# Optimization experiments

Measured on AMD Instinct MI355X. Metric: run time of the kernel, lower is better.

The kernel has to match this reference:

```python
"""One inference step of a 1-layer hybrid streaming encoder trunk (chunk-causal, CHUNK = 64).

Layer (sandwich RMSNorm around every sub-layer):
  h = x
  h += 0.5 * post1(SwiGLU_1(pre1(h)))                     # macaron half-step FFN
  u  = pre_m(h); z = u @ w_in                              # ONE combined input projection
  z -> [q | k | v | x_in | B | C | gate_att | gate_conv]
  A: chunk-band attention: every frame attends to its own chunk and the previous 8 chunks,
     learned per-head bias indexed by clipped relative distance (no rotary / absolute pos)
  B: short gated conv: B * causal_depthwise_conv3(C * x_in)
  m  = sigmoid(gate_att) * (A @ w_att_out) + sigmoid(gate_conv) * (B @ w_conv_out)
  h += post_m(m @ w_out)                                   # ONE output projection
  h += 0.5 * post2(SwiGLU_2(pre2(h)))                     # macaron half-step FFN
  h += post_ple(sigmoid(h @ w_ple_gate) * (p[l] @ w_ple_proj))   # per-layer input embedding

Inputs:
  x_prompt (BATCH, SEQ, D_MODEL), x_sample (DEC_BATCH, DEC_SEQ, D_MODEL)
  cache_k, cache_v (DEPTH, DEC_BATCH, min(512, PAST_LEN), N_HEADS, HEAD_DIM): newest K/V rows
  cache_conv (DEPTH, DEC_BATCH, CONV_WIDTH-1, D_CONV): last 2 conv-input rows (C * x_in)
  p_prompt (DEPTH, BATCH, SEQ, 256), p_sample (DEPTH, DEC_BATCH, DEC_SEQ, 256), weights.
Output tuple:
  y_prompt (BATCH, SEQ, D_MODEL), y_sample (DEC_BATCH, DEC_SEQ, D_MODEL),
  new_k_prompt, new_v_prompt (DEPTH, BATCH, min(512, SEQ), N_HEADS, HEAD_DIM)   last readable rows
  new_conv_prompt (DEPTH, BATCH, CONV_WIDTH-1, D_CONV)
  new_k_sample, new_v_sample (DEPTH, DEC_BATCH, DEC_SEQ, N_HEADS, HEAD_DIM)     new rows to append
  new_conv_sample (DEPTH, DEC_BATCH, CONV_WIDTH-1, D_CONV)                       updated conv buffer
"""
import functools
import jax, jax.numpy as jnp
from jax import lax

D_MODEL = 1024
BATCH = 8
SEQ = 8192
DEPTH = 1
DEC_BATCH = 32
DEC_SEQ = 16
PAST_LEN = 2048

CHUNK = 64
LEFT_CHUNKS = 8
ATT_WINDOW = LEFT_CHUNKS * CHUNK
BAND = (LEFT_CHUNKS + 1) * CHUNK
N_HEADS = 8
HEAD_DIM = 64
D_ATT = N_HEADS * HEAD_DIM
D_CONV = D_MODEL // 2
CONV_WIDTH = 3
MAX_REL = 128
D_FF = 2816
D_PLE = 256
N_NORMS = 7
EPS = 1e-6
NEG_INF = -1e30
SPLITS = (D_ATT, 2 * D_ATT, 3 * D_ATT, 3 * D_ATT + D_CONV, 3 * D_ATT + 2 * D_CONV,
          3 * D_ATT + 3 * D_CONV, 3 * D_ATT + 3 * D_CONV + D_MODEL)
D_IN = 3 * D_ATT + 3 * D_CONV + 2 * D_MODEL


def rmsnorm(x, g):
    xf = x.astype(jnp.float32)
    y = xf * lax.rsqrt(jnp.mean(xf * xf, axis=-1, keepdims=True) + EPS) * g.astype(jnp.float32)
    return y.astype(x.dtype)


def swiglu(x, w_gate, w_up, w_down):
    return (jax.nn.silu(x @ w_gate) * (x @ w_up)) @ w_down


def rel_bias_lookup(table, d):
    idx = jnp.clip(d, -MAX_REL, MAX_REL) + MAX_REL
    return table[:, idx].astype(jnp.float32)


def chunk_band_attention(q, k, v, table):
    S = q.shape[1]
    nc = S // CHUNK
    n = jnp.arange(BAND)
    i = jnp.arange(CHUNK)
    bias = rel_bias_lookup(table, i[:, None] + ATT_WINDOW - n[None, :])
    c = jnp.arange(nc)
    valid = (c[:, None] * CHUNK - ATT_WINDOW + n[None, :]) >= 0
    scale = HEAD_DIM ** -0.5
    pad = ((ATT_WINDOW, 0), (0, 0), (0, 0))

    def one_seq(args):
        qs, ks, vs = args
        kp = jnp.pad(ks, pad).reshape(nc + LEFT_CHUNKS, CHUNK, N_HEADS, HEAD_DIM)
        vp = jnp.pad(vs, pad).reshape(nc + LEFT_CHUNKS, CHUNK, N_HEADS, HEAD_DIM)
        kb = jnp.concatenate([kp[j:j + nc] for j in range(LEFT_CHUNKS + 1)], axis=1)
        vb = jnp.concatenate([vp[j:j + nc] for j in range(LEFT_CHUNKS + 1)], axis=1)
        qc = qs.reshape(nc, CHUNK, N_HEADS, HEAD_DIM)
        s = jnp.einsum('cqhd,ckhd->chqk', qc, kb).astype(jnp.float32) * scale + bias[None]
        s = jnp.where(valid[:, None, None, :], s, NEG_INF)
        p = jax.nn.softmax(s, axis=-1).astype(vs.dtype)
        o = jnp.einsum('chqk,ckhd->cqhd', p, vb)
        return o.reshape(S, D_ATT)

    return lax.map(one_seq, (q, k, v))


def cached_band_attention(q, k, v, k_cache, v_cache, table):
    Lc = k_cache.shape[1]
    T = q.shape[1]
    kk = jnp.concatenate([k_cache.astype(k.dtype), k], axis=1)
    vv = jnp.concatenate([v_cache.astype(v.dtype), v], axis=1)
    d = (Lc + jnp.arange(T))[:, None] - jnp.arange(Lc + T)[None, :]
    bias = rel_bias_lookup(table, d)
    s = jnp.einsum('bqhd,bkhd->bhqk', q, kk).astype(jnp.float32) * (HEAD_DIM ** -0.5) + bias[None]
    p = jax.nn.softmax(s, axis=-1).astype(vv.dtype)
    o = jnp.einsum('bhqk,bkhd->bqhd', p, vv)
    return o.reshape(q.shape[0], T, D_ATT)


def short_conv(s, prefix, w):
    T = s.shape[1]
    sf = jnp.concatenate([prefix.astype(s.dtype), s], axis=1)
    y = sum(sf[:, j:j + T] * w[j] for j in range(CONV_WIDTH))
    return y, sf[:, -(CONV_WIDTH - 1):]


def layer_forward(h, p_l, conv_prefix, attend, norm_g, w1_gate, w1_up, w1_down, w_in, conv_w,
                  w_att_out, w_conv_out, w_out, w2_gate, w2_up, w2_down, w_ple_gate, w_ple_proj):
    Bn, T, _ = h.shape
    h = h + 0.5 * rmsnorm(swiglu(rmsnorm(h, norm_g[0]), w1_gate, w1_up, w1_down), norm_g[1])
    u = rmsnorm(h, norm_g[2])
    z = u @ w_in
    q, k, v, x_in, b_gate, c_gate, g_att, g_conv = jnp.split(z, SPLITS, axis=-1)
    q = q.reshape(Bn, T, N_HEADS, HEAD_DIM)
    k = k.reshape(Bn, T, N_HEADS, HEAD_DIM)
    v = v.reshape(Bn, T, N_HEADS, HEAD_DIM)
    o_att = attend(q, k, v)
    conv_y, conv_state = short_conv(c_gate * x_in, conv_prefix, conv_w)
    y_conv = b_gate * conv_y
    m = jax.nn.sigmoid(g_att) * (o_att @ w_att_out) + jax.nn.sigmoid(g_conv) * (y_conv @ w_conv_out)
    h = h + rmsnorm(m @ w_out, norm_g[3])
    h = h + 0.5 * rmsnorm(swiglu(rmsnorm(h, norm_g[4]), w2_gate, w2_up, w2_down), norm_g[5])
    h = h + rmsnorm(jax.nn.sigmoid(h @ w_ple_gate) * (p_l @ w_ple_proj), norm_g[6])
    return h, k, v, conv_state


def setup_inputs(seed: int = 0) -> dict:
    key = jax.random.key(seed)
    ks = jax.random.split(key, 24)
    f32 = jnp.float32
    att_cache = min(ATT_WINDOW, PAST_LEN)

    def w(k, shape, fan_in):
        return jax.random.normal(k, shape, f32) * (fan_in ** -0.5)

    return {
        "x_prompt": jax.random.normal(ks[0], (BATCH, SEQ, D_MODEL), f32),
        "x_sample": jax.random.normal(ks[1], (DEC_BATCH, DEC_SEQ, D_MODEL), f32),
        "cache_k": jax.random.normal(ks[2], (DEPTH, DEC_BATCH, att_cache, N_HEADS, HEAD_DIM), f32),
        "cache_v": jax.random.normal(ks[3], (DEPTH, DEC_BATCH, att_cache, N_HEADS, HEAD_DIM), f32),
        "cache_conv": jax.random.normal(ks[4], (DEPTH, DEC_BATCH, CONV_WIDTH - 1, D_CONV), f32),
        "p_prompt": jax.random.normal(ks[5], (DEPTH, BATCH, SEQ, D_PLE), f32),
        "p_sample": jax.random.normal(ks[6], (DEPTH, DEC_BATCH, DEC_SEQ, D_PLE), f32),
        "norm_g": 1.0 + 0.05 * jax.random.normal(ks[7], (DEPTH, N_NORMS, D_MODEL), f32),
        "w1_gate": w(ks[8], (DEPTH, D_MODEL, D_FF), D_MODEL),
        "w1_up": w(ks[9], (DEPTH, D_MODEL, D_FF), D_MODEL),
        "w1_down": w(ks[10], (DEPTH, D_FF, D_MODEL), D_FF),
        "w_in": w(ks[11], (DEPTH, D_MODEL, D_IN), D_MODEL),
        "conv_w": w(ks[12], (DEPTH, CONV_WIDTH, D_CONV), CONV_WIDTH),
        "rel_bias": 0.2 * jax.random.normal(ks[13], (DEPTH, N_HEADS, 2 * MAX_REL + 1), f32),
        "w_att_out": w(ks[14], (DEPTH, D_ATT, D_MODEL), D_ATT),
        "w_conv_out": w(ks[15], (DEPTH, D_CONV, D_MODEL), D_CONV),
        "w_out": w(ks[16], (DEPTH, D_MODEL, D_MODEL), D_MODEL),
        "w2_gate": w(ks[17], (DEPTH, D_MODEL, D_FF), D_MODEL),
        "w2_up": w(ks[18], (DEPTH, D_MODEL, D_FF), D_MODEL),
        "w2_down": w(ks[19], (DEPTH, D_FF, D_MODEL), D_FF),
        "w_ple_gate": w(ks[20], (DEPTH, D_MODEL, D_MODEL), D_MODEL),
        "w_ple_proj": w(ks[21], (DEPTH, D_PLE, D_MODEL), D_PLE),
    }


def reference(x_prompt, x_sample, cache_k, cache_v, cache_conv, p_prompt, p_sample, norm_g,
              w1_gate, w1_up, w1_down, w_in, conv_w, rel_bias, w_att_out, w_conv_out, w_out,
              w2_gate, w2_up, w2_down, w_ple_gate, w_ple_proj):
    hp, hs = x_prompt, x_sample
    kp_l, vp_l, cp_l, ks_l, vs_l, cs_l = [], [], [], [], [], []
    for l in range(DEPTH):
        weights = (norm_g[l], w1_gate[l], w1_up[l], w1_down[l], w_in[l], conv_w[l],
                   w_att_out[l], w_conv_out[l], w_out[l], w2_gate[l], w2_up[l], w2_down[l],
                   w_ple_gate[l], w_ple_proj[l])
        attend_p = functools.partial(chunk_band_attention, table=rel_bias[l])
        prefix_p = jnp.zeros((hp.shape[0], CONV_WIDTH - 1, D_CONV), hp.dtype)
        hp, k_p, v_p, c_p = layer_forward(hp, p_prompt[l], prefix_p, attend_p, *weights)
        keep = min(ATT_WINDOW, k_p.shape[1])
        kp_l.append(k_p[:, -keep:])
        vp_l.append(v_p[:, -keep:])
        cp_l.append(c_p)
        attend_s = functools.partial(cached_band_attention, k_cache=cache_k[l], v_cache=cache_v[l],
                                     table=rel_bias[l])
        hs, k_s, v_s, c_s = layer_forward(hs, p_sample[l], cache_conv[l], attend_s, *weights)
        ks_l.append(k_s)
        vs_l.append(v_s)
        cs_l.append(c_s)
    return (hp, hs, jnp.stack(kp_l), jnp.stack(vp_l), jnp.stack(cp_l),
            jnp.stack(ks_l), jnp.stack(vs_l), jnp.stack(cs_l))
```

## Files before the change

### kernel.hip

```cpp
#include <hip/hip_runtime.h>
#include <hip/hip_cooperative_groups.h>
#include <cstdio>
#include <cstdint>
namespace cg = cooperative_groups;

#define LAS __attribute__((address_space(3)))
typedef unsigned short bf16_t;
typedef short bf16x8 __attribute__((ext_vector_type(8)));
typedef short s16x4 __attribute__((ext_vector_type(4)));
typedef float f32x4 __attribute__((ext_vector_type(4)));
typedef float f32x16 __attribute__((ext_vector_type(16)));
typedef unsigned u32x4 __attribute__((ext_vector_type(4)));
typedef unsigned u32x2 __attribute__((ext_vector_type(2)));

constexpr int MP = 65536, MS = 512, MT = MP + MS;
constexpr int D = 1024, FF = 2816, DIN = 5120, DA = 512, DPLE = 256;
constexpr int SEQ = 8192, NB = 8, SB = 32, ST = 16, SKV = 576;
constexpr int KROWS = MP + SB * SKV;
constexpr float EPS = 1e-6f;

constexpr size_t O_Y = 0;
constexpr size_t O_KP = (size_t)MT * D;
constexpr size_t O_VP = O_KP + (size_t)NB * 512 * 512;
constexpr size_t O_CP = O_VP + (size_t)NB * 512 * 512;
constexpr size_t O_KS = O_CP + (size_t)NB * 2 * 512;
constexpr size_t O_VS = O_KS + (size_t)SB * ST * 512;
constexpr size_t O_CS = O_VS + (size_t)SB * ST * 512;
constexpr size_t O_END = O_CS + (size_t)SB * 2 * 512;

constexpr size_t WS_W1GU = 0;
constexpr size_t WS_W1D  = WS_W1GU + (size_t)2 * FF * D * 2;
constexpr size_t WS_WIN  = WS_W1D + (size_t)D * FF * 2;
constexpr size_t WS_WAO  = WS_WIN + (size_t)DIN * D * 2;
constexpr size_t WS_WCO  = WS_WAO + (size_t)D * DA * 2;
constexpr size_t WS_WOUT = WS_WCO + (size_t)D * DA * 2;
constexpr size_t WS_W2GU = WS_WOUT + (size_t)D * D * 2;
constexpr size_t WS_W2D  = WS_W2GU + (size_t)2 * FF * D * 2;
constexpr size_t WS_WPG  = WS_W2D + (size_t)D * FF * 2;
constexpr size_t WS_WPP  = WS_WPG + (size_t)D * D * 2;
constexpr size_t WS_PB   = WS_WPP + (size_t)D * DPLE * 2;
constexpr size_t WS_AN   = WS_PB + (size_t)MT * DPLE * 2;
constexpr size_t WS_F    = WS_AN + (size_t)MT * D * 2;
constexpr size_t WS_BIG  = WS_F + (size_t)MT * D * 2;
constexpr size_t WS_ACT  = WS_BIG;
constexpr size_t WS_Q    = WS_BIG;
constexpr size_t WS_K    = WS_Q + (size_t)MT * 512 * 2;
constexpr size_t WS_VT   = WS_K + (size_t)KROWS * 512 * 2;
constexpr size_t WS_VTS  = WS_VT + (size_t)NB * 512 * SEQ * 2;
constexpr size_t WS_S    = WS_VTS + (size_t)SB * 512 * SKV * 2;
constexpr size_t WS_BG   = WS_S + (size_t)MT * 512 * 2;
constexpr size_t WS_SA   = WS_BG + (size_t)MT * 512 * 2;
constexpr size_t WS_SC   = WS_SA + (size_t)MT * D * 2;
constexpr size_t WS_END  = WS_SC + (size_t)MT * D * 2;
constexpr size_t WS_MM   = WS_Q;
constexpr size_t WS_ATT  = WS_F;
constexpr size_t WS_YC   = WS_F + (size_t)MT * 512 * 2;
static_assert(WS_ACT + (size_t)MT * FF * 2 <= WS_END, "act overlay");
static_assert(WS_MM + (size_t)MT * D * 2 <= WS_S, "mm overlay");
constexpr size_t WS_CTL = WS_END, CTL_WORDS_BYTES = 32768, SS_BYTES = (size_t)2 * MT * 4, CTL_BYTES = CTL_WORDS_BYTES + SS_BYTES;
constexpr size_t WS_SS = WS_CTL + CTL_WORDS_BYTES;
constexpr size_t WS_FS = WS_CTL + CTL_BYTES, FS_ONE = (size_t)MS * D * 4;
constexpr size_t WS_RS = WS_FS + 11 * FS_ONE;
constexpr size_t WS_X = WS_RS + (size_t)3 * MT * 4;
constexpr size_t WS_TOTAL = WS_X + (size_t)4 * 258 * 4 * 256 * 4;
static_assert(WS_TOTAL <= ((size_t)1 << 30), "workspace");

constexpr int LDS_BYTES = 131072 + 1024 + 4096 + 1024;

__device__ __forceinline__ unsigned cvt_pk_bf16(float lo, float hi) { unsigned r; asm volatile("v_cvt_pk_bf16_f32 %0, %1, %2" : "=v"(r) : "v"(lo), "v"(hi)); return r; }
__device__ __forceinline__ float bf_lo(unsigned u) { return __builtin_bit_cast(float, u << 16); }
__device__ __forceinline__ float bf_hi(unsigned u) { return __builtin_bit_cast(float, u & 0xffff0000u); }
__device__ __forceinline__ float sigmoidf_(float x) { return __builtin_amdgcn_rcpf(1.f + __expf(-x)); }
__device__ __forceinline__ int tid_now() { int t = threadIdx.x; asm volatile("" : "+v"(t)); return t; }
__device__ __forceinline__ float wave_sum(float v) {
#pragma unroll
    for (int o = 32; o >= 1; o >>= 1) v += __shfl_xor(v, o);
    return v;
}

namespace pg8 {
constexpr int BM = 256, BK = 64, HALF = 128, HTB = HALF * BK * 2, STAGE_BYTES = 8 * HTB, NXCD = 8, WGM = 4;
__host__ __device__ __forceinline__ int lds_byte(int r, int c) { const int st = (r >> 4) * 2 + (c >> 5), rr = r & 15, cc = c & 31, ob = rr * 64 + cc * 2; return st * 1024 + (ob ^ (((ob >> 9) & 1) << 5)); }
__host__ __device__ __forceinline__ void stage_rc(int b, int& R, int& C) { const int st = b / 1024, sb = b % 1024, swz = sb ^ (((sb >> 9) & 1) << 5); R = (st >> 1) * 16 + swz / 64; C = (st & 1) * 32 + (swz % 64) / 2; }
__host__ __device__ __forceinline__ int perm32(int rho) { const int n = rho >> 4, i = rho & 15; return 8 * (i >> 2) + 4 * n + (i & 3); }

struct Unit { int pm, pn; };
struct Gemm { const bf16_t* A; const bf16_t* Bt; int K, ld; };

struct StaticOrder {
    int nM, nN, nwg, G, c;
    __host__ __device__ void init(int M, int N, int G_, int c_) { nM = M / BM; nN = N / BM; nwg = nM * nN; G = G_; c = c_; }
    __host__ __device__ bool next(int i, Unit& u) const {
        const long L = (long)i * G + c; if (L >= nwg) return false;
        int wgid = (int)L; { const int q = nwg / NXCD, r = nwg % NXCD, xcd = wgid % NXCD, off = wgid / NXCD; wgid = (xcd < r ? xcd * (q + 1) : r * (q + 1) + (xcd - r) * q) + off; }
        const int nig = WGM * nN, gid = wgid / nig, fm = gid * WGM, gsz = (nM - fm) < WGM ? (nM - fm) : WGM;
        u.pm = fm + ((wgid % nig) % gsz); u.pn = (wgid % nig) / gsz; return true;
    }
};

template <class Epi, class Sched>
__device__ __forceinline__ void gemm_phase(LAS unsigned char* lds, const Gemm g, const Sched& S, const Epi& E) {
    int tid_ = threadIdx.x; asm volatile("" : "+v"(tid_));
    const int tid = tid_, wid = __builtin_amdgcn_readfirstlane(tid >> 6), lane = tid & 63, wr = wid >> 2, wc = wid & 3, fr = lane & 15, fq = lane >> 4;
    const int K = g.K, ld = g.ld, nt = K / BK;
    unsigned voffA[2], voffB[2];
#pragma unroll
    for (int i = 0; i < 2; ++i) { int R, C; stage_rc(tid * 16 + i * 8192, R, C); const int Rb = (R & ~31) + perm32(R & 31);
        voffA[i] = (unsigned)(R * ld + C) * 2u; voffB[i] = (unsigned)(Rb * ld + C) * 2u; }
    const size_t kstep = (size_t)(BK * 2);
    const size_t hstep = (size_t)HALF * ld * 2;
    const size_t tstep = 2 * hstep;
    const unsigned ldsw = (unsigned)wid * 1024u;
    const int aoff = lds_byte(wr * 64 + fr, fq * 8), boff = lds_byte(wc * 32 + fr, fq * 8);
#define PG8_SA(b, h) (((b) * 2 + (h)) * HTB)
#define PG8_SB(b, h) ((4 + (b) * 2 + (h)) * HTB)
#define PG8_STAGE(bufoff, gbase, voff) do { _Pragma("unroll") for (int _i = 0; _i < 2; ++_i) \
        __builtin_amdgcn_global_load_lds((const unsigned*)((const char*)(gbase) + (voff)[_i]), (LAS unsigned*)(lds + (bufoff) + ldsw + _i * 8192), 16, 0, 0); } while (0)
#define PG8_LDA(dst, b, h) do { _Pragma("unroll") for (int m = 0; m < 4; ++m) _Pragma("unroll") for (int k = 0; k < 2; ++k) dst[m][k] = *(const LAS bf16x8*)(lds + PG8_SA(b, h) + aoff + m * 2048 + k * 1024); } while (0)
#define PG8_LDB(dst, b, h) do { _Pragma("unroll") for (int n = 0; n < 2; ++n) _Pragma("unroll") for (int k = 0; k < 2; ++k) dst[n][k] = *(const LAS bf16x8*)(lds + PG8_SB(b, h) + boff + n * 2048 + k * 1024); } while (0)
#define PG8_MMA(ai, bj, At, Bt) do { __builtin_amdgcn_s_setprio(1); _Pragma("unroll") for (int m = 0; m < 4; ++m) _Pragma("unroll") for (int n = 0; n < 2; ++n) _Pragma("unroll") for (int k = 0; k < 2; ++k) \
        acc[ai][bj][m][n] = __builtin_amdgcn_mfma_f32_16x16x32_bf16(Bt[n][k], At[m][k], acc[ai][bj][m][n], 0, 0, 0); __builtin_amdgcn_s_setprio(0); } while (0)
#define PG8_WAIT_V(n) asm volatile("s_waitcnt vmcnt(" #n ")" ::: "memory")
#define PG8_WAIT_L(n) asm volatile("s_waitcnt lgkmcnt(" #n ")" ::: "memory")
#define PG8_BAR __builtin_amdgcn_s_barrier()
#define PG8_SCHED __builtin_amdgcn_sched_barrier(0)
    Unit cur, nxt; int ui = 0;
    if (!S.next(0, cur)) return;
    f32x4 acc[2][2][4][2];
#pragma unroll
    for (int a = 0; a < 2; ++a)
#pragma unroll
        for (int b = 0; b < 2; ++b)
#pragma unroll
            for (int m = 0; m < 4; ++m)
#pragma unroll
                for (int n = 0; n < 2; ++n) acc[a][b][m][n] = (f32x4){0.f, 0.f, 0.f, 0.f};
    bf16x8 At[4][2], B0[2][2], B1[2][2];
    const char* cA = (const char*)g.A + (size_t)cur.pm * tstep; const char* cB = (const char*)g.Bt + (size_t)cur.pn * tstep;
    PG8_STAGE(PG8_SB(0, 0), cB, voffB); PG8_STAGE(PG8_SB(0, 1), cB + hstep, voffB); PG8_STAGE(PG8_SA(0, 0), cA, voffA); PG8_STAGE(PG8_SA(0, 1), cA + hstep, voffA);
    if (wr == 1) PG8_BAR;
    PG8_WAIT_V(2); PG8_BAR;
    PG8_STAGE(PG8_SB(1, 0), cB + kstep, voffB); PG8_STAGE(PG8_SA(1, 0), cA + kstep, voffA); PG8_STAGE(PG8_SB(1, 1), cB + hstep + kstep, voffB);
    PG8_WAIT_V(6); PG8_BAR;
    for (;;) {
        const bool has_next = S.next(ui + 1, nxt);
        const char* nA = has_next ? (const char*)g.A + (size_t)nxt.pm * tstep : cA; const char* nB = has_next ? (const char*)g.Bt + (size_t)nxt.pn * tstep : cB;
        for (int t = 0; t < nt; t += 2) {
            const bool last = (t == nt - 2);
            const char* a1 = cA + (size_t)(t + 1) * kstep;
            const char* a2 = last ? nA : cA + (size_t)(t + 2) * kstep; const char* b2 = last ? nB : cB + (size_t)(t + 2) * kstep;
            const char* a3 = a2 + kstep; const char* b3 = b2 + kstep;
            PG8_LDB(B0, 0, 0); PG8_LDB(B1, 0, 1); PG8_SCHED; PG8_LDA(At, 0, 0); PG8_STAGE(PG8_SA(1, 1), a1 + hstep, voffA);
            PG8_WAIT_V(8); PG8_WAIT_L(0); PG8_BAR; PG8_MMA(0, 0, At, B0); PG8_MMA(0, 1, At, B1); PG8_BAR; PG8_SCHED;
            PG8_LDA(At, 0, 1); PG8_STAGE(PG8_SB(0, 0), b2, voffB); PG8_STAGE(PG8_SB(0, 1), b2 + hstep, voffB); PG8_STAGE(PG8_SA(0, 0), a2, voffA);
            PG8_WAIT_V(8); PG8_WAIT_L(0); PG8_BAR; PG8_MMA(1, 0, At, B0); PG8_MMA(1, 1, At, B1); PG8_BAR; PG8_SCHED;
            PG8_LDB(B0, 1, 0); PG8_LDB(B1, 1, 1); PG8_SCHED; PG8_LDA(At, 1, 0); PG8_STAGE(PG8_SA(0, 1), a2 + hstep, voffA);
            PG8_WAIT_V(8); PG8_WAIT_L(0); PG8_BAR; PG8_MMA(0, 0, At, B0); PG8_MMA(0, 1, At, B1); PG8_BAR; PG8_SCHED;
            PG8_LDA(At, 1, 1); PG8_STAGE(PG8_SB(1, 0), b3, voffB); PG8_STAGE(PG8_SB(1, 1), b3 + hstep, voffB); PG8_STAGE(PG8_SA(1, 0), a3, voffA);
            PG8_WAIT_V(8); PG8_WAIT_L(0); PG8_BAR; PG8_MMA(1, 0, At, B0); PG8_MMA(1, 1, At, B1); PG8_BAR; PG8_SCHED;
        }
        if (wr == 0) PG8_BAR;
        E(acc, cur, wr, wc, fr, fq);
        if (!has_next) break;
#pragma unroll
        for (int a = 0; a < 2; ++a)
#pragma unroll
            for (int b = 0; b < 2; ++b)
#pragma unroll
                for (int m = 0; m < 4; ++m)
#pragma unroll
                    for (int n = 0; n < 2; ++n) acc[a][b][m][n] = (f32x4){0.f, 0.f, 0.f, 0.f};
        cur = nxt; cA = nA; cB = nB; ++ui;
        if (wr == 1) PG8_BAR;
    }
    PG8_WAIT_V(0);
    PG8_BAR;
#undef PG8_SA
#undef PG8_SB
#undef PG8_STAGE
#undef PG8_LDA
#undef PG8_LDB
#undef PG8_MMA
#undef PG8_WAIT_V
#undef PG8_WAIT_L
#undef PG8_BAR
#undef PG8_SCHED
}

typedef f32x4 Acc[2][2][4][2];
struct OneUnit { int pm, pn; bool valid;
    __device__ __forceinline__ bool next(int i, Unit& u) const { if (i != 0 || !valid) return false; u.pm = pm; u.pn = pn; return true; } };

__device__ __forceinline__ u32x4 pack8(const f32x4 a, const f32x4 b) {
    u32x4 w; w.x = cvt_pk_bf16(a[0], a[1]); w.y = cvt_pk_bf16(a[2], a[3]); w.z = cvt_pk_bf16(b[0], b[1]); w.w = cvt_pk_bf16(b[2], b[3]); return w;
}
__device__ __forceinline__ void unpack8(const u32x4 w, f32x4& a, f32x4& b) {
    a = (f32x4){bf_lo(w.x), bf_hi(w.x), bf_lo(w.y), bf_hi(w.y)}; b = (f32x4){bf_lo(w.z), bf_hi(w.z), bf_lo(w.w), bf_hi(w.w)};
}

template <int MODE> struct EpiStd {
    bf16_t* O; const bf16_t* G; int ldc;
    __device__ __forceinline__ void operator()(const Acc& acc, const Unit& u, int wr, int wc, int fr, int fq) const {
        const int row0 = u.pm * BM + wr * 64 + fr, col0 = u.pn * BM + wc * 32 + 8 * fq;
#pragma unroll
        for (int ai = 0; ai < 2; ++ai)
#pragma unroll
            for (int m = 0; m < 4; ++m) {
                const size_t ro = (size_t)(row0 + ai * HALF + m * 16) * ldc + col0;
#pragma unroll
                for (int bj = 0; bj < 2; ++bj) {
                    f32x4 v0 = acc[ai][bj][m][0], v1 = acc[ai][bj][m][1];
                    if (MODE == 1 || MODE == 2) { f32x4 g0, g1; unpack8(*(const u32x4*)(G + ro + bj * HALF), g0, g1); v0 = v0 * g0; v1 = v1 * g1; }
                    if (MODE == 2) { f32x4 o0, o1; unpack8(*(const u32x4*)(O + ro + bj * HALF), o0, o1); v0 = v0 + o0; v1 = v1 + o1; }
                    if (MODE == 3) { f32x4 o0, o1; unpack8(*(const u32x4*)(O + ro + bj * HALF), o0, o1);
#pragma unroll
                        for (int i = 0; i < 4; ++i) { v0[i] = sigmoidf_(v0[i]) * o0[i]; v1[i] = sigmoidf_(v1[i]) * o1[i]; } }
                    *(u32x4*)(O + ro + bj * HALF) = pack8(v0, v1);
                }
            }
    }
};

struct EpiPartialG {
    float* FS; const bf16_t* G;
    __device__ __forceinline__ void operator()(const Acc& acc, const Unit& u, int wr, int wc, int fr, int fq) const {
        const int rl0 = (u.pm - MP / BM) * BM + wr * 64 + fr, col0 = u.pn * BM + wc * 32 + 8 * fq;
#pragma unroll
        for (int ai = 0; ai < 2; ++ai)
#pragma unroll
            for (int m = 0; m < 4; ++m) {
                const int rl = rl0 + ai * HALF + m * 16;
                float* p = FS + (size_t)rl * D + col0; const bf16_t* gp = G + (size_t)(MP + rl) * D + col0;
#pragma unroll
                for (int bj = 0; bj < 2; ++bj) { f32x4 g0, g1; unpack8(*(const u32x4*)(gp + bj * HALF), g0, g1);
                    *(f32x4*)(p + bj * HALF) = acc[ai][bj][m][0] * g0; *(f32x4*)(p + bj * HALF + 4) = acc[ai][bj][m][1] * g1; }
            }
    }
};

struct EpiPartial {
    float* FS;
    __device__ __forceinline__ void operator()(const Acc& acc, const Unit& u, int wr, int wc, int fr, int fq) const {
        const int row0 = (u.pm - MP / BM) * BM + wr * 64 + fr, col0 = u.pn * BM + wc * 32 + 8 * fq;
#pragma unroll
        for (int ai = 0; ai < 2; ++ai)
#pragma unroll
            for (int m = 0; m < 4; ++m) {
                float* p = FS + (size_t)(row0 + ai * HALF + m * 16) * D + col0;
#pragma unroll
                for (int bj = 0; bj < 2; ++bj) { *(f32x4*)(p + bj * HALF) = acc[ai][bj][m][0]; *(f32x4*)(p + bj * HALF + 4) = acc[ai][bj][m][1]; }
            }
    }
};

struct EpiGateUp {
    bf16_t* O; const float* rs; const float* ss;
    __device__ __forceinline__ void operator()(const Acc& acc, const Unit& u, int wr, int wc, int fr, int fq) const {
        const int row0 = u.pm * BM + wr * 64 + fr, col0 = u.pn * HALF + wc * 32 + 8 * fq;
#pragma unroll
        for (int ai = 0; ai < 2; ++ai)
#pragma unroll
            for (int m = 0; m < 4; ++m) {
                f32x4 v0, v1; const int rrow = row0 + ai * HALF + m * 16; const float rr = (ss != nullptr && u.pm < MP / BM) ? __builtin_amdgcn_rsqf(ss[rrow] * (1.f / D) + EPS) : rs[rrow];
#pragma unroll
                for (int i = 0; i < 4; ++i) { const float g0 = acc[ai][0][m][0][i] * rr, g1 = acc[ai][0][m][1][i] * rr;
                    v0[i] = g0 * sigmoidf_(g0) * (acc[ai][1][m][0][i] * rr); v1[i] = g1 * sigmoidf_(g1) * (acc[ai][1][m][1][i] * rr); }
                *(u32x4*)(O + (size_t)(row0 + ai * HALF + m * 16) * FF + col0) = pack8(v0, v1);
            }
    }
};

struct EpiWin {
    bf16_t *Q, *Kb, *Vt, *Vts, *Sb, *Bg, *SA, *SC; float* out; const float* rstd_; const float* ss;
    __device__ __forceinline__ float rstd_of(int r) const { return r < MP ? __builtin_amdgcn_rsqf(ss[r] * (1.f / D) + EPS) : rstd_[r]; }
    __device__ __forceinline__ void operator()(const Acc& acc, const Unit& u, int wr, int wc, int fr, int fq) const {
        const int pn = u.pn, pm = u.pm;
        const int row0 = pm * BM + wr * 64 + fr, cl0 = wc * 32 + 8 * fq;
        const bool samp = pm >= MP / BM;
        if (pn < 2 || pn >= 10) {
            bf16_t* base; int ldc, colt; float sc = 1.f; bool sg = false;
            if (pn < 2) { base = Q; ldc = 512; colt = pn * 256; sc = 0.125f * 1.4426950408889634f; }
            else if (pn < 12) { base = Bg; ldc = 512; colt = (pn - 10) * 256; }
            else if (pn < 16) { base = SA; ldc = 1024; colt = (pn - 12) * 256; sg = true; }
            else { base = SC; ldc = 1024; colt = (pn - 16) * 256; sg = true; }
#pragma unroll
            for (int ai = 0; ai < 2; ++ai)
#pragma unroll
                for (int m = 0; m < 4; ++m) {
                    const size_t ro = (size_t)(row0 + ai * HALF + m * 16) * ldc + colt + cl0; const float rr = sc * rstd_of(row0 + ai * HALF + m * 16);
#pragma unroll
                    for (int bj = 0; bj < 2; ++bj) {
                        f32x4 v0 = acc[ai][bj][m][0] * rr, v1 = acc[ai][bj][m][1] * rr;
                        if (sg) {
#pragma unroll
                            for (int i = 0; i < 4; ++i) { v0[i] = sigmoidf_(v0[i]); v1[i] = sigmoidf_(v1[i]); } }
                        *(u32x4*)(base + ro + bj * HALF) = pack8(v0, v1);
                    }
                }
        } else if (pn < 4) {
            const int colt = (pn - 2) * 256 + cl0;
            const bool wout = samp || ((pm & 31) >= 30);
#pragma unroll
            for (int ai = 0; ai < 2; ++ai)
#pragma unroll
                for (int m = 0; m < 4; ++m) {
                    const int r = row0 + ai * HALF + m * 16;
                    size_t krow, orow;
                    if (samp) { const int rs = r - MP; krow = (size_t)MP + (size_t)(rs >> 4) * SKV + 512 + (rs & 15); orow = O_KS + (size_t)rs * 512; }
                    else { krow = r; orow = O_KP + ((size_t)(r >> 13) * 512 + ((r & 8191) - 7680)) * 512; }
                    const float rr = rstd_of(r);
#pragma unroll
                    for (int bj = 0; bj < 2; ++bj) {
                        const f32x4 v0 = acc[ai][bj][m][0] * rr, v1 = acc[ai][bj][m][1] * rr;
                        *(u32x4*)(Kb + krow * 512 + colt + bj * HALF) = pack8(v0, v1);
                        if (wout) { *(f32x4*)(out + orow + colt + bj * HALF) = v0; *(f32x4*)(out + orow + colt + bj * HALF + 4) = v1; }
                    }
                }
        } else if (pn < 6) {
// ... 428 lines not shown

__global__ void __launch_bounds__(512, 2) fwd_kernel(Args a) {
    extern __shared__ __attribute__((aligned(16))) unsigned char lds_raw[];
    LAS unsigned char* lds = (LAS unsigned char*)lds_raw;
    cg::grid_group grid = cg::this_grid();
    const int lo = a.ph_lo, hi = a.ph_hi, G = gridDim.x, tid = threadIdx.x;
    volatile LAS unsigned* bst = (volatile LAS unsigned*)(lds + 131072 + 1008);
    if (tid == 0) { bst[0] = 0u; bst[1] = 0u; }
    __syncthreads();
    XcdBarrier xbar = xcd_barrier_post((unsigned*)(a.ws + WS_CTL), bst);
    unsigned char* ws = a.ws;
    bf16_t* W1GU = (bf16_t*)(ws + WS_W1GU); bf16_t* W1D = (bf16_t*)(ws + WS_W1D); bf16_t* WIN = (bf16_t*)(ws + WS_WIN); bf16_t* WAO = (bf16_t*)(ws + WS_WAO);
    bf16_t* WCO = (bf16_t*)(ws + WS_WCO); bf16_t* WOUT = (bf16_t*)(ws + WS_WOUT); bf16_t* W2GU = (bf16_t*)(ws + WS_W2GU); bf16_t* W2D = (bf16_t*)(ws + WS_W2D);
    bf16_t* WPG = (bf16_t*)(ws + WS_WPG); bf16_t* WPP = (bf16_t*)(ws + WS_WPP); bf16_t* PB = (bf16_t*)(ws + WS_PB); bf16_t* AN = (bf16_t*)(ws + WS_AN);
    bf16_t* F = (bf16_t*)(ws + WS_F); bf16_t* ACT = (bf16_t*)(ws + WS_ACT); bf16_t* Qb = (bf16_t*)(ws + WS_Q); bf16_t* Kb = (bf16_t*)(ws + WS_K);
    bf16_t* Vt = (bf16_t*)(ws + WS_VT); bf16_t* Vts = (bf16_t*)(ws + WS_VTS); bf16_t* Sb = (bf16_t*)(ws + WS_S); bf16_t* Bg = (bf16_t*)(ws + WS_BG);
    bf16_t* SA = (bf16_t*)(ws + WS_SA); bf16_t* SC = (bf16_t*)(ws + WS_SC); bf16_t* MM = (bf16_t*)(ws + WS_MM); bf16_t* ATT = (bf16_t*)(ws + WS_ATT); bf16_t* YC = (bf16_t*)(ws + WS_YC);
    float* H = a.out + O_Y;
    float* FSP = (float*)(ws + WS_FS);
    float* RS = (float*)(ws + WS_RS);
    unsigned* CW = (unsigned*)(ws + WS_CTL);
    bf16_t* HB = (bf16_t*)(a.out + O_Y);
    const float* ng = a.in[I_NG];
#define IN(k) (lo <= (k) && (k) < hi)
#define SEAM(k) do { if (IN(k) && IN((k) + 1)) xcd_barrier(xbar); } while (0)
    if (lo < 0) grid.sync();

    auto ident = [](int cb, int& c0, int& r0) { c0 = 64 * cb; r0 = 64 * cb; };
    auto gate = [](int cb, int& c0, int& r0) { c0 = 64 * cb; r0 = 256 * (cb >> 1) + 64 * (cb & 1); };
    auto up = [](int cb, int& c0, int& r0) { c0 = 64 * cb; r0 = 256 * (cb >> 1) + 128 + 64 * (cb & 1); };
    auto winmap = [](int db, int& c0, int& r0) { r0 = 64 * db; const int pn = db >> 2, q = db & 3;
        if (pn < 6) c0 = 256 * pn + 64 * q; else if (pn < 10) c0 = (q < 2 ? 1536 : 2560) + 128 * (pn - 6) + 64 * (q & 1); else if (pn < 12) c0 = 2048 + 256 * (pn - 10) + 64 * q; else c0 = 3072 + 256 * (pn - 12) + 64 * q; };
    if (IN(0)) {
        LAS float* t = (LAS float*)lds;
        int job = 0;
        tr_matrix(t, job, G, (int)blockIdx.x, a.in[I_W1G], FF, D, FF / 64, W1GU, D, gate, ng + 0 * D);
        tr_matrix(t, job, G, (int)blockIdx.x, a.in[I_W1U], FF, D, FF / 64, W1GU, D, up, ng + 0 * D);
        norm_rows<0, false, 1, 1>(a, NormP{nullptr, nullptr, 0, nullptr, HB, nullptr, nullptr, 0.f, RS + 0 * MT, nullptr});
    }
    SEAM(0);
    if (IN(1)) { pg8::Gemm g{HB, W1GU, D, D}; pg8::StaticOrder S; S.init(MT, 2 * FF, G, blockIdx.x); pg8::EpiGateUp E{ACT, RS + 0 * MT, nullptr}; pg8::gemm_phase(lds, g, S, E);
        constexpr int NB = (MT / 256) * (2 * FF / 256) % 256;
        const int me = (int)blockIdx.x - NB, nw = G - NB;
        if (me >= 0) { LAS float* t = (LAS float*)lds; int job = 0;
            tr_matrix(t, job, nw, me, a.in[I_W1D], D, FF, D / 64, W1D, FF, ident);
            tr_matrix(t, job, nw, me, a.in[I_WIN], DIN, D, DIN / 64, WIN, D, winmap, ng + 2 * D);
            tr_matrix(t, job, nw, me, a.in[I_WAO], D, DA, D / 64, WAO, DA, ident);
            tr_matrix(t, job, nw, me, a.in[I_WCO], D, DA, D / 64, WCO, DA, ident);
            tr_matrix(t, job, nw, me, a.in[I_WOUT], D, D, D / 64, WOUT, D, ident); } }
    SEAM(1);
    if (IN(2)) {
        { pg8::Gemm g{ACT, W1D, FF, FF}; pg8::StaticOrder S; S.init(MP, D, G, blockIdx.x);
          EpiX<0> E{ws, a.out, ng, lds}; pg8::gemm_phase(lds, g, S, E); }
        { const int id = blockIdx.x, ks = id % 11, t = id / 11;
          pg8::Gemm g2{ACT + ks * (FF / 11), W1D + ks * (FF / 11), FF / 11, FF}; pg8::OneUnit S2{MP / 256 + (t >> 2), t & 3, id < 8 * 11}; pg8::EpiPartial E2{FSP + (size_t)ks * MS * D}; pg8::gemm_phase(lds, g2, S2, E2); }
        sample_norm<1, 1>(a, fused_normp<0>(ws, a.out, ng), CW + CW_SAMPLE + 0, 8 * 11);
    }
    SEAM(2);
    if (IN(4)) { pg8::Gemm g{HB, WIN, D, D}; pg8::StaticOrder S; S.init(MT, DIN, G, blockIdx.x); pg8::EpiWin E{Qb, Kb, Vt, Vts, Sb, Bg, SA, SC, a.out, RS + 1 * MT, (const float*)(ws + WS_SS) + 0 * MT}; pg8::gemm_phase(lds, g, S, E);
        constexpr int NB = (MT / 256) * (DIN / 256) % 256;
        const int me = (int)blockIdx.x - NB, nw = G - NB;
        if (me >= 0) {
            LAS float* t = (LAS float*)lds; int job = 0;
            for (int b = 0; b < SB; ++b)
                tr_matrix(t, job, nw, me, a.in[I_CV] + (size_t)b * 512 * 512, 512, 512, 8, Vts + (size_t)b * 512 * SKV, SKV, ident);
            for (size_t i = (size_t)me * 512 + threadIdx.x; i < (size_t)SB * 512 * 512 / 8; i += (size_t)nw * 512) {
                const size_t e = i * 8; const int b = (int)(e >> 18), rem = (int)(e & 262143);
                const float* src = a.in[I_CK] + e;
                *(u32x4*)(Kb + ((size_t)MP + (size_t)b * SKV) * 512 + rem) = pg8::pack8(*(const f32x4*)src, *(const f32x4*)(src + 4));
            } } }
    SEAM(4);
    if (IN(5)) {
        const float* rb = a.in[I_RB];
        for (int u = blockIdx.x; u < NB * 8 * 32 + SB * 8; u += G) {
            if (u < NB * 8 * 32) { const int j = u & 31, h = (u >> 5) & 7, b = u >> 8;
                attn_unit(lds, Qb + ((size_t)b * SEQ + j * 256) * 512 + h * 64, ATT + ((size_t)b * SEQ + j * 256) * 512 + h * 64, Kb + (size_t)b * SEQ * 512 + h * 64,
                          Vt + ((size_t)b * 512 + h * 64) * SEQ, SEQ, rb + h * 257, 4 * j, 4, false);
            } else { const int us = u - NB * 8 * 32, h = us & 7, b = us >> 3;
                attn_unit(lds, Qb + ((size_t)MP + b * ST) * 512 + h * 64, ATT + ((size_t)MP + b * ST) * 512 + h * 64, Kb + ((size_t)MP + (size_t)b * SKV) * 512 + h * 64,
                          Vts + ((size_t)b * 512 + h * 64) * SKV, SKV, rb + h * 257, 8, 1, true);
            }
        }
        const float* cw = a.in[I_CW]; const float* cc = a.in[I_CC];
        for (size_t i = (size_t)blockIdx.x * 512 + tid; i < (size_t)(MT / 4) * 64; i += (size_t)G * 512) {
            const int r0 = (int)(i >> 6) * 4, c = (int)(i & 63) * 8;
            int t0; const float* pre = nullptr;
            if (r0 < MP) t0 = r0 & 8191; else { const int rs = r0 - MP; t0 = rs & 15; pre = cc + (size_t)(rs >> 4) * 2 * 512; }
            f32x4 sa[6], sb[6], ba[4], bb[4];
#pragma unroll
            for (int k = 0; k < 4; ++k) { pg8::unpack8(*(const u32x4*)(Sb + (size_t)(r0 + k) * 512 + c), sa[k + 2], sb[k + 2]); pg8::unpack8(*(const u32x4*)(Bg + (size_t)(r0 + k) * 512 + c), ba[k], bb[k]); }
            if (t0 != 0) { pg8::unpack8(*(const u32x4*)(Sb + (size_t)(r0 - 2) * 512 + c), sa[0], sb[0]); pg8::unpack8(*(const u32x4*)(Sb + (size_t)(r0 - 1) * 512 + c), sa[1], sb[1]); }
            else if (pre) { sa[0] = *(const f32x4*)(pre + c); sb[0] = *(const f32x4*)(pre + c + 4); sa[1] = *(const f32x4*)(pre + 512 + c); sb[1] = *(const f32x4*)(pre + 512 + c + 4); }
            else { sa[0] = (f32x4){0.f, 0.f, 0.f, 0.f}; sb[0] = sa[0]; sa[1] = sa[0]; sb[1] = sa[0]; }
            const f32x4 w0a = *(const f32x4*)(cw + c), w0b = *(const f32x4*)(cw + c + 4), w1a = *(const f32x4*)(cw + 512 + c), w1b = *(const f32x4*)(cw + 512 + c + 4),
                        w2a = *(const f32x4*)(cw + 1024 + c), w2b = *(const f32x4*)(cw + 1024 + c + 4);
#pragma unroll
            for (int k = 0; k < 4; ++k) {
                const f32x4 ya = ba[k] * (sa[k] * w0a + sa[k + 1] * w1a + sa[k + 2] * w2a), yb = bb[k] * (sb[k] * w0b + sb[k + 1] * w1b + sb[k + 2] * w2b);
                *(u32x4*)(YC + (size_t)(r0 + k) * 512 + c) = pg8::pack8(ya, yb);
            }
        }
    }
    SEAM(5);
    if (IN(6)) {
        const int id = blockIdx.x, ks = id & 1, ts = id >> 1, me6 = id - 16, nw6 = G - 16;
        { pg8::Gemm g{ATT, WAO, DA, DA}; pg8::StaticOrder S; S.init(MP, D, G, blockIdx.x); pg8::EpiStd<1> E{MM, SA, D}; pg8::gemm_phase(lds, g, S, E); }
        { pg8::Gemm g2{ATT + ks * 256, WAO + ks * 256, 256, DA}; pg8::OneUnit S2{MP / 256 + (ts >> 2), ts & 3, id < 16}; pg8::EpiPartialG E2{FSP + (size_t)ks * MS * D, SA}; pg8::gemm_phase(lds, g2, S2, E2); }
        if (me6 >= 0) { LAS float* t = (LAS float*)lds; int job = 0;
            tr_matrix(t, job, nw6, me6, a.in[I_W2G], FF, D, FF / 64, W2GU, D, gate, ng + 4 * D);
            tr_matrix(t, job, nw6, me6, a.in[I_W2U], FF, D, FF / 64, W2GU, D, up, ng + 4 * D); }
        { pg8::Gemm g{YC, WCO, DA, DA}; pg8::StaticOrder S; S.init(MP, D, G, blockIdx.x); pg8::EpiStd<2> E{MM, SC, D}; pg8::gemm_phase(lds, g, S, E); }
        { pg8::Gemm g2{YC + ks * 256, WCO + ks * 256, 256, DA}; pg8::OneUnit S2{MP / 256 + (ts >> 2), ts & 3, id < 16}; pg8::EpiPartialG E2{FSP + (size_t)(2 + ks) * MS * D, SC}; pg8::gemm_phase(lds, g2, S2, E2); }
        if (me6 >= 0) { LAS float* t = (LAS float*)lds; int job = 0; tr_matrix(t, job, nw6, me6, a.in[I_W2D], D, FF, D / 64, W2D, FF, ident); }
        arrive_and_wait(CW + CW_SAMPLE + 4, 16u, id < 16, id * 8 < MS);
        { const int tn = tid_now(), lane = tn & 63, wv = tn >> 6;
          for (int r = id * 8 + wv; r < MS; r += G * 8) {
#pragma unroll
              for (int i = 0; i < 4; ++i) { const size_t o = (size_t)r * D + 256 * i + 4 * lane;
                  const f32x4 v = *(const f32x4*)(FSP + o) + *(const f32x4*)(FSP + (size_t)MS * D + o) + *(const f32x4*)(FSP + (size_t)2 * MS * D + o) + *(const f32x4*)(FSP + (size_t)3 * MS * D + o);
                  u32x2 w; w.x = cvt_pk_bf16(v[0], v[1]); w.y = cvt_pk_bf16(v[2], v[3]); *(u32x2*)(MM + (size_t)(MP + r) * D + 256 * i + 4 * lane) = w; } } }
    }
    SEAM(6);
    if (IN(7)) {
        { pg8::Gemm g{MM, WOUT, D, D}; pg8::StaticOrder S; S.init(MP, D, G, blockIdx.x);
          EpiX<1> E{ws, a.out, ng, lds}; pg8::gemm_phase(lds, g, S, E); }
        { const int id = blockIdx.x, ks = id % 4, t = id / 4;
          pg8::Gemm g2{MM + ks * (D / 4), WOUT + ks * (D / 4), D / 4, D}; pg8::OneUnit S2{MP / 256 + (t >> 2), t & 3, id < 8 * 4}; pg8::EpiPartial E2{FSP + (size_t)ks * MS * D}; pg8::gemm_phase(lds, g2, S2, E2); }
        sample_norm<1, 1>(a, fused_normp<1>(ws, a.out, ng), CW + CW_SAMPLE + 1, 8 * 4);
    }
    SEAM(7);
    if (IN(9)) { pg8::Gemm g{HB, W2GU, D, D}; pg8::StaticOrder S; S.init(MT, 2 * FF, G, blockIdx.x); pg8::EpiGateUp E{ACT, RS + 2 * MT, (const float*)(ws + WS_SS) + 1 * MT}; pg8::gemm_phase(lds, g, S, E);
        constexpr int NB = (MT / 256) * (2 * FF / 256) % 256;
        const int me = (int)blockIdx.x - NB, nw = G - NB;
        if (me >= 0) { LAS float* t = (LAS float*)lds; int job = 0;
            tr_matrix(t, job, nw, me, a.in[I_WPG], D, D, D / 64, WPG, D, ident);
            tr_matrix(t, job, nw, me, a.in[I_WPP], D, DPLE, D / 64, WPP, DPLE, ident);
            for (size_t i = (size_t)me * 512 + threadIdx.x; i < (size_t)MT * DPLE / 8; i += (size_t)nw * 512) {
                const size_t e = i * 8; const float* src = e < (size_t)MP * DPLE ? a.in[I_PP] + e : a.in[I_PS] + (e - (size_t)MP * DPLE);
                *(u32x4*)(PB + e) = pg8::pack8(*(const f32x4*)src, *(const f32x4*)(src + 4));
            } } }
    SEAM(9);
    if (IN(10)) {
        { pg8::Gemm g{ACT, W2D, FF, FF}; pg8::StaticOrder S; S.init(MP, D, G, blockIdx.x);
          EpiX<2> E{ws, a.out, ng, lds}; pg8::gemm_phase(lds, g, S, E); }
        { const int id = blockIdx.x, ks = id % 11, t = id / 11;
          pg8::Gemm g2{ACT + ks * (FF / 11), W2D + ks * (FF / 11), FF / 11, FF}; pg8::OneUnit S2{MP / 256 + (t >> 2), t & 3, id < 8 * 11}; pg8::EpiPartial E2{FSP + (size_t)ks * MS * D}; pg8::gemm_phase(lds, g2, S2, E2); }
        sample_norm<0, 2>(a, fused_normp<2>(ws, a.out, ng), CW + CW_SAMPLE + 2, 8 * 11);
    }
    SEAM(10);
    if (IN(12)) {
        const int id = blockIdx.x;
        { pg8::Gemm g{PB, WPP, DPLE, DPLE}; pg8::StaticOrder S; S.init(MP, D, G, blockIdx.x); pg8::EpiStd<0> E{F, nullptr, D}; pg8::gemm_phase(lds, g, S, E);
          pg8::OneUnit S2{MP / 256 + (id >> 2), id & 3, id < 8}; pg8::gemm_phase(lds, g, S2, E); }
        { pg8::Gemm g{AN, WPG, D, D}; pg8::StaticOrder S; S.init(MP, D, G, blockIdx.x);
          EpiX<3> E{ws, a.out, ng, lds}; pg8::gemm_phase(lds, g, S, E); }
        { const int ks = id % 4, t = id / 4;
          pg8::Gemm g2{AN + ks * (D / 4), WPG + ks * (D / 4), D / 4, D}; pg8::OneUnit S2{MP / 256 + (t >> 2), t & 3, id < 8 * 4}; pg8::EpiPartial E2{FSP + (size_t)ks * MS * D}; pg8::gemm_phase(lds, g2, S2, E2); }
        sample_norm<2, 0, true>(a, fused_normp<3>(ws, a.out, ng), CW + CW_SAMPLE + 3, 8 * 4);
    }
#undef IN
#undef SEAM
}

constexpr int N_PHASES = 14;
#ifndef ONE_LAUNCH
#define ONE_LAUNCH 1
#endif
extern "C" void kernel_launch(void* const* d_in, const int* in_sizes, int n_in, void* d_out, int out_size, void* d_ws, size_t ws_size, hipStream_t stream) {
    static int grid = 0;
    if (grid == 0) {
        if (n_in != 22 || (size_t)out_size != O_END || ws_size < WS_TOTAL) { fprintf(stderr, "kernel_launch: unexpected shapes (n_in %d out %d ws %zu need %zu)\n", n_in, out_size, ws_size, (size_t)WS_END); grid = -1; return; }
        int dev = 0, cus = 0, per_cu = 0;
        (void)hipGetDevice(&dev); (void)hipDeviceGetAttribute(&cus, hipDeviceAttributeMultiprocessorCount, dev);
        if (hipFuncSetAttribute((const void*)fwd_kernel, hipFuncAttributeMaxDynamicSharedMemorySize, LDS_BYTES) != hipSuccess) { fprintf(stderr, "kernel_launch: hipFuncSetAttribute failed\n"); grid = -1; return; }
        if (hipOccupancyMaxActiveBlocksPerMultiprocessor(&per_cu, (const void*)fwd_kernel, 512, LDS_BYTES) != hipSuccess || per_cu < 1) { fprintf(stderr, "kernel_launch: occupancy query gave %d\n", per_cu); per_cu = 1; }
        (void)hipGetLastError();
        grid = cus * per_cu;
    }
    if (grid < 0) return;
    Args a{};
    for (int i = 0; i < 22; ++i) a.in[i] = (const float*)d_in[i];
    a.out = (float*)d_out; a.ws = (unsigned char*)d_ws;
#if ONE_LAUNCH
    if (hipMemsetAsync((char*)d_ws + WS_CTL, 0, CTL_BYTES, stream) != hipSuccess) { fprintf(stderr, "kernel_launch: memset of the barrier words failed\n"); return; }
    a.ph_lo = 0; a.ph_hi = N_PHASES;
    void* args[] = {&a};
    hipError_t e = hipLaunchCooperativeKernel((const void*)fwd_kernel, dim3(grid), dim3(512), args, LDS_BYTES, stream);
    if (e != hipSuccess) fprintf(stderr, "cooperative launch failed: %s (grid %d)\n", hipGetErrorString(e), grid);
#else
    for (int p = 0; p < N_PHASES; ++p) { a.ph_lo = p; a.ph_hi = p + 1; hipLaunchKernelGGL(fwd_kernel, dim3(grid), dim3(512), LDS_BYTES, stream, a); }
#endif
}
```

Measured before the change: 3.863 ms.

## Fold sample rows into main out-proj GEMMs and widen conv row groups

Phase 6 previously ran the prompt rows through the main GEMMs and handled the 512 sample rows with a separate split-K partial GEMM. That path needed a cross-block arrive/wait and a reduction pass over fp32 partials. Both att-out and conv-out GEMMs now cover all MT rows through the standard static order, which removes the split-K pass, the barrier and the partial buffers, and the transposes move to the blocks left idle by the GEMM tiling. Separately, the depthwise conv loop now processes 8 rows per thread instead of 4, so the two-row halo loads are amortised over more rows, at the cost of more registers.

```diff
diff --git a/kernel.hip b/kernel.hip
--- a/kernel.hip
+++ b/kernel.hip
@@ -71,7 +71,6 @@
 __device__ __forceinline__ float bf_lo(unsigned u) { return __builtin_bit_cast(float, u << 16); }
 __device__ __forceinline__ float bf_hi(unsigned u) { return __builtin_bit_cast(float, u & 0xffff0000u); }
 __device__ __forceinline__ float sigmoidf_(float x) { return __builtin_amdgcn_rcpf(1.f + __expf(-x)); }
-__device__ __forceinline__ int tid_now() { int t = threadIdx.x; asm volatile("" : "+v"(t)); return t; }
 __device__ __forceinline__ float wave_sum(float v) {
 #pragma unroll
     for (int o = 32; o >= 1; o >>= 1) v += __shfl_xor(v, o);
@@ -217,23 +216,6 @@
                         for (int i = 0; i < 4; ++i) { v0[i] = sigmoidf_(v0[i]) * o0[i]; v1[i] = sigmoidf_(v1[i]) * o1[i]; } }
                     *(u32x4*)(O + ro + bj * HALF) = pack8(v0, v1);
                 }
-            }
-    }
-};
-
-struct EpiPartialG {
-    float* FS; const bf16_t* G;
-    __device__ __forceinline__ void operator()(const Acc& acc, const Unit& u, int wr, int wc, int fr, int fq) const {
-        const int rl0 = (u.pm - MP / BM) * BM + wr * 64 + fr, col0 = u.pn * BM + wc * 32 + 8 * fq;
-#pragma unroll
-        for (int ai = 0; ai < 2; ++ai)
-#pragma unroll
-            for (int m = 0; m < 4; ++m) {
-                const int rl = rl0 + ai * HALF + m * 16;
-                float* p = FS + (size_t)rl * D + col0; const bf16_t* gp = G + (size_t)(MP + rl) * D + col0;
-#pragma unroll
-                for (int bj = 0; bj < 2; ++bj) { f32x4 g0, g1; unpack8(*(const u32x4*)(gp + bj * HALF), g0, g1);
-                    *(f32x4*)(p + bj * HALF) = acc[ai][bj][m][0] * g0; *(f32x4*)(p + bj * HALF + 4) = acc[ai][bj][m][1] * g1; }
             }
     }
 };
@@ -828,20 +810,21 @@
             }
         }
         const float* cw = a.in[I_CW]; const float* cc = a.in[I_CC];
-        for (size_t i = (size_t)blockIdx.x * 512 + tid; i < (size_t)(MT / 4) * 64; i += (size_t)G * 512) {
-            const int r0 = (int)(i >> 6) * 4, c = (int)(i & 63) * 8;
+        constexpr int RG = 8;
+        for (size_t i = (size_t)blockIdx.x * 512 + tid; i < (size_t)(MT / RG) * 64; i += (size_t)G * 512) {
+            const int r0 = (int)(i >> 6) * RG, c = (int)(i & 63) * 8;
             int t0; const float* pre = nullptr;
             if (r0 < MP) t0 = r0 & 8191; else { const int rs = r0 - MP; t0 = rs & 15; pre = cc + (size_t)(rs >> 4) * 2 * 512; }
-            f32x4 sa[6], sb[6], ba[4], bb[4];
-#pragma unroll
-            for (int k = 0; k < 4; ++k) { pg8::unpack8(*(const u32x4*)(Sb + (size_t)(r0 + k) * 512 + c), sa[k + 2], sb[k + 2]); pg8::unpack8(*(const u32x4*)(Bg + (size_t)(r0 + k) * 512 + c), ba[k], bb[k]); }
+            f32x4 sa[RG + 2], sb[RG + 2], ba[RG], bb[RG];
+#pragma unroll
+            for (int k = 0; k < RG; ++k) { pg8::unpack8(*(const u32x4*)(Sb + (size_t)(r0 + k) * 512 + c), sa[k + 2], sb[k + 2]); pg8::unpack8(*(const u32x4*)(Bg + (size_t)(r0 + k) * 512 + c), ba[k], bb[k]); }
             if (t0 != 0) { pg8::unpack8(*(const u32x4*)(Sb + (size_t)(r0 - 2) * 512 + c), sa[0], sb[0]); pg8::unpack8(*(const u32x4*)(Sb + (size_t)(r0 - 1) * 512 + c), sa[1], sb[1]); }
             else if (pre) { sa[0] = *(const f32x4*)(pre + c); sb[0] = *(const f32x4*)(pre + c + 4); sa[1] = *(const f32x4*)(pre + 512 + c); sb[1] = *(const f32x4*)(pre + 512 + c + 4); }
             else { sa[0] = (f32x4){0.f, 0.f, 0.f, 0.f}; sb[0] = sa[0]; sa[1] = sa[0]; sb[1] = sa[0]; }
             const f32x4 w0a = *(const f32x4*)(cw + c), w0b = *(const f32x4*)(cw + c + 4), w1a = *(const f32x4*)(cw + 512 + c), w1b = *(const f32x4*)(cw + 512 + c + 4),
                         w2a = *(const f32x4*)(cw + 1024 + c), w2b = *(const f32x4*)(cw + 1024 + c + 4);
 #pragma unroll
-            for (int k = 0; k < 4; ++k) {
+            for (int k = 0; k < RG; ++k) {
                 const f32x4 ya = ba[k] * (sa[k] * w0a + sa[k + 1] * w1a + sa[k + 2] * w2a), yb = bb[k] * (sb[k] * w0b + sb[k + 1] * w1b + sb[k + 2] * w2b);
                 *(u32x4*)(YC + (size_t)(r0 + k) * 512 + c) = pg8::pack8(ya, yb);
             }
@@ -849,22 +832,14 @@
     }
     SEAM(5);
     if (IN(6)) {
-        const int id = blockIdx.x, ks = id & 1, ts = id >> 1, me6 = id - 16, nw6 = G - 16;
-        { pg8::Gemm g{ATT, WAO, DA, DA}; pg8::StaticOrder S; S.init(MP, D, G, blockIdx.x); pg8::EpiStd<1> E{MM, SA, D}; pg8::gemm_phase(lds, g, S, E); }
-        { pg8::Gemm g2{ATT + ks * 256, WAO + ks * 256, 256, DA}; pg8::OneUnit S2{MP / 256 + (ts >> 2), ts & 3, id < 16}; pg8::EpiPartialG E2{FSP + (size_t)ks * MS * D, SA}; pg8::gemm_phase(lds, g2, S2, E2); }
+        constexpr int NB6 = (MT / 256) * (D / 256) % 256;
+        const int me6 = (int)blockIdx.x - NB6, nw6 = G - NB6;
+        { pg8::Gemm g{ATT, WAO, DA, DA}; pg8::StaticOrder S; S.init(MT, D, G, blockIdx.x); pg8::EpiStd<1> E{MM, SA, D}; pg8::gemm_phase(lds, g, S, E); }
         if (me6 >= 0) { LAS float* t = (LAS float*)lds; int job = 0;
             tr_matrix(t, job, nw6, me6, a.in[I_W2G], FF, D, FF / 64, W2GU, D, gate, ng + 4 * D);
             tr_matrix(t, job, nw6, me6, a.in[I_W2U], FF, D, FF / 64, W2GU, D, up, ng + 4 * D); }
-        { pg8::Gemm g{YC, WCO, DA, DA}; pg8::StaticOrder S; S.init(MP, D, G, blockIdx.x); pg8::EpiStd<2> E{MM, SC, D}; pg8::gemm_phase(lds, g, S, E); }
-        { pg8::Gemm g2{YC + ks * 256, WCO + ks * 256, 256, DA}; pg8::OneUnit S2{MP / 256 + (ts >> 2), ts & 3, id < 16}; pg8::EpiPartialG E2{FSP + (size_t)(2 + ks) * MS * D, SC}; pg8::gemm_phase(lds, g2, S2, E2); }
+        { pg8::Gemm g{YC, WCO, DA, DA}; pg8::StaticOrder S; S.init(MT, D, G, blockIdx.x); pg8::EpiStd<2> E{MM, SC, D}; pg8::gemm_phase(lds, g, S, E); }
         if (me6 >= 0) { LAS float* t = (LAS float*)lds; int job = 0; tr_matrix(t, job, nw6, me6, a.in[I_W2D], D, FF, D / 64, W2D, FF, ident); }
-        arrive_and_wait(CW + CW_SAMPLE + 4, 16u, id < 16, id * 8 < MS);
-        { const int tn = tid_now(), lane = tn & 63, wv = tn >> 6;
-          for (int r = id * 8 + wv; r < MS; r += G * 8) {
-#pragma unroll
-              for (int i = 0; i < 4; ++i) { const size_t o = (size_t)r * D + 256 * i + 4 * lane;
-                  const f32x4 v = *(const f32x4*)(FSP + o) + *(const f32x4*)(FSP + (size_t)MS * D + o) + *(const f32x4*)(FSP + (size_t)2 * MS * D + o) + *(const f32x4*)(FSP + (size_t)3 * MS * D + o);
-                  u32x2 w; w.x = cvt_pk_bf16(v[0], v[1]); w.y = cvt_pk_bf16(v[2], v[3]); *(u32x2*)(MM + (size_t)(MP + r) * D + 256 * i + 4 * lane) = w; } } }
     }
     SEAM(6);
     if (IN(7)) {
```

Result: no change. 3.853 ms (-0.3%).
